# Performance work log

Hardware: AMD Instinct MI355X
Metric: run time of the kernel (lower is better)

## Reference

```python
import jax, jax.numpy as jnp
from jax import lax


D_MODEL = 1024
BATCH = 16
SEQ = 2048
DEPTH = 4

N_EVEN = (DEPTH + 1) // 2
N_ODD = DEPTH // 2
HEAD_DIM = 64
EPS = 1e-6

A_WIDTH = D_MODEL // 2
A_EXPAND = 128
A_HEADS = A_WIDTH // A_EXPAND
A_HEAD_V = A_WIDTH // A_HEADS
A_CHUNK = 32

B_WIDTH = D_MODEL - A_WIDTH
B_HEADS = B_WIDTH // HEAD_DIM
DILATED_PATTERNS = ((128, 1), (512, 4), (2048, 16))
B_QBLOCK = 128
EVEN_IN = 4 * A_WIDTH + 3 * B_WIDTH

C_HEADS = D_MODEL // HEAD_DIM
C_KV_HEADS = 4
C_GROUP = C_HEADS // C_KV_HEADS
C_KV_WIDTH = C_KV_HEADS * HEAD_DIM
CMP_LEN = 32
CMP_STRIDE = 16
CMP_HIDDEN = 2 * HEAD_DIM
SLC_BLOCK = 64
SLC_TOPN = 8
SLC_QBLOCK = 32
WIN = 512
WIN_QBLOCK = 128
ODD_IN = D_MODEL + 6 * C_KV_WIDTH + 3 * C_HEADS

D_FF = -(-8 * D_MODEL // (3 * 256)) * 256


def rms_norm(x, g):
    xf = x.astype(jnp.float32)
    y = xf * lax.rsqrt(jnp.mean(xf * xf, axis=-1, keepdims=True) + EPS)
    return (y * g.astype(jnp.float32)).astype(x.dtype)


def alibi_slopes(n):
    return 2.0 ** (-8.0 * jnp.arange(1, n + 1, dtype=jnp.float32) / n)


def hgrn2(q, f_logit, v, gate, lb, o_gain):
    Bn, S, _ = q.shape
    f32 = jnp.float32
    f = lb + (1.0 - lb) * jax.nn.sigmoid(f_logit.astype(f32))
    log_f = jnp.log(f)
    k = 1.0 - f
    q = jax.nn.silu(q.astype(f32))
    v = v.astype(f32)
    n_chunk = S // A_CHUNK

    def chunks(t, d):
        return t.reshape(Bn, n_chunk, A_CHUNK, A_HEADS, d).transpose(1, 0, 3, 2, 4)

    qc, kc, lc = chunks(q, A_EXPAND), chunks(k, A_EXPAND), chunks(log_f, A_EXPAND)
    vc = chunks(v, A_HEAD_V)
    causal = jnp.tril(jnp.ones((A_CHUNK, A_CHUNK), dtype=bool))[:, :, None]

    def step(state, inp):
        qb, kb, vb, lf = inp
        b = jnp.cumsum(lf, axis=-2)
        b_last = b[..., -1:, :]
        diff = b[..., :, None, :] - b[..., None, :, :]
        decay = jnp.exp(jnp.where(causal, diff, -jnp.inf))
        scores = jnp.einsum('bhtk,bhsk,bhtsk->bhts', qb, kb, decay)
        out = (jnp.einsum('bhts,bhsv->bhtv', scores, vb)
               + jnp.einsum('bhtk,bhkv->bhtv', qb * jnp.exp(b), state))
        new_state = (jnp.exp(b_last)[..., 0, :, None] * state
                     + jnp.einsum('bhsk,bhsv->bhkv', kb * jnp.exp(b_last - b), vb))
        return new_state, out

    state0 = jnp.zeros((Bn, A_HEADS, A_EXPAND, A_HEAD_V), f32)
    _, o = lax.scan(step, state0, (qc, kc, vc, lc))
    o = o.transpose(1, 0, 3, 2, 4).reshape(Bn, S, A_HEADS, A_HEAD_V)
    o = o * lax.rsqrt(jnp.mean(o * o, axis=-1, keepdims=True) + EPS)
    return o.reshape(Bn, S, A_WIDTH) * o_gain.astype(f32) * jax.nn.silu(gate.astype(f32))


def dilated_branch(q, k, v, window, dilation, slopes):
    Bn, H, S, dh = q.shape
    L = S // dilation
    w = window // dilation
    qb = min(B_QBLOCK, L)
    nb = L // qb

    def sub(t):
        return t.reshape(Bn, H, L, dilation, dh).transpose(0, 1, 3, 2, 4)

    pad = ((0, 0), (0, 0), (0, 0), (w, 0), (0, 0))
    kp = jnp.pad(sub(k), pad)
    vp = jnp.pad(sub(v), pad)
    kidx = jnp.arange(nb)[:, None] * qb + jnp.arange(qb + w)[None, :]
    k_band = kp[:, :, :, kidx]
    v_band = vp[:, :, :, kidx]
    q_blk = sub(q).reshape(Bn, H, dilation, nb, qb, dh)
    j = jnp.arange(qb)[:, None] - jnp.arange(qb + w)[None, :] + w
    valid = (j >= 0) & (j <= w) & (kidx[:, None, :] >= w)
    s = (jnp.einsum('bhrnqd,bhrnkd->bhrnqk', q_blk, k_band) * dh ** -0.5
         - slopes[:, None, None, None, None] * (j * dilation).astype(jnp.float32))
    s = jnp.where(valid, s, -jnp.inf)
    m = jnp.max(s, axis=-1, keepdims=True)
    e = jnp.exp(s - m)
    l = jnp.sum(e, axis=-1, keepdims=True)
    o = jnp.einsum('bhrnqk,bhrnkd->bhrnqd', e, v_band) / l
    lse = (m + jnp.log(l))[..., 0]
    o = o.reshape(Bn, H, dilation, L, dh).transpose(0, 1, 3, 2, 4).reshape(Bn, H, S, dh)
    lse = lse.reshape(Bn, H, dilation, L).transpose(0, 1, 3, 2).reshape(Bn, H, S)
    return o, lse


def hybrid_mixer(h, w_in, lb, o_gain, q_gain, k_gain, w_out):
    Bn, S, _ = h.shape
    dt = h.dtype
    proj = h @ w_in
    split_at = [A_WIDTH * i for i in range(1, 5)] + [4 * A_WIDTH + B_WIDTH * i for i in range(1, 3)]
    a_q, a_f, a_i, a_g, b_q, b_k, b_v = jnp.split(proj, split_at, axis=-1)
    a_out = hgrn2(a_q, a_f, a_i, a_g, lb, o_gain)

    def heads(t):
        return t.reshape(Bn, S, B_HEADS, HEAD_DIM).transpose(0, 2, 1, 3).astype(jnp.float32)

    q = rms_norm(heads(b_q), q_gain)
    k = rms_norm(heads(b_k), k_gain)
    v = heads(b_v)
    slopes = alibi_slopes(B_HEADS)
    outs, lses = zip(*[dilated_branch(q, k, v, win, dil, slopes) for (win, dil) in DILATED_PATTERNS])
    wts = jax.nn.softmax(jnp.stack(lses), axis=0)
    b_out = jnp.einsum('nbhs,nbhsd->bshd', wts, jnp.stack(outs)).reshape(Bn, S, B_WIDTH)
    mixed = jnp.concatenate([a_out, b_out], axis=-1).astype(dt)
    return mixed @ w_out


def nsa_mixer(h, w_in, q_gain, k_gain, cmp_pe, cmp_w1, cmp_w2, w_out):
    Bn, S, _ = h.shape
    dt = h.dtype
    f32 = jnp.float32
    scale = HEAD_DIM ** -0.5
    proj = h @ w_in
    q, kc, vc, ks, vs, kw, vw, g = jnp.split(
        proj, [D_MODEL + C_KV_WIDTH * i for i in range(7)], axis=-1)
    q = rms_norm(q.reshape(Bn, S, C_KV_HEADS, C_GROUP, HEAD_DIM)
                 .transpose(0, 2, 3, 1, 4).astype(f32), q_gain)

    def kv_heads(t):
        return t.reshape(Bn, S, C_KV_HEADS, HEAD_DIM).transpose(0, 2, 1, 3).astype(f32)

    kc, vc, ks, vs, kw, vw = (kv_heads(t) for t in (kc, vc, ks, vs, kw, vw))
    ks = rms_norm(ks, k_gain[1])
    kw = rms_norm(kw, k_gain[2])
    gates = jax.nn.sigmoid(g.astype(f32)).reshape(Bn, S, 3, C_KV_HEADS, C_GROUP).transpose(2, 0, 3, 4, 1)[..., None]
    slopes = alibi_slopes(C_HEADS).reshape(C_KV_HEADS, C_GROUP)
    pos = jnp.arange(S)

    n_cmp = (S - CMP_LEN) // CMP_STRIDE + 1
    cidx = jnp.arange(n_cmp)[:, None] * CMP_STRIDE + jnp.arange(CMP_LEN)[None, :]

    def compress(t, pe, w1, w2):
        blocks = t[:, :, cidx] + pe.astype(f32)
        blocks = blocks.reshape(Bn, C_KV_HEADS, n_cmp, CMP_LEN * HEAD_DIM)
        return jax.nn.silu(blocks @ w1.astype(f32)) @ w2.astype(f32)

    k_cmp = rms_norm(compress(kc, cmp_pe[0], cmp_w1[0], cmp_w2[0]), k_gain[0])
    v_cmp = compress(vc, cmp_pe[1], cmp_w1[1], cmp_w2[1])
    dist_c = (pos[:, None] - cidx[:, -1][None, :]).astype(f32)
    s_c = (jnp.einsum('bgjtd,bgnd->bgjtn', q, k_cmp) * scale
           - slopes[None, :, :, None, None] * dist_c)
    s_c = jnp.where(dist_c >= 0, s_c, -jnp.inf)
    m_c = jnp.max(s_c, axis=-1, keepdims=True)
    e_c = jnp.exp(s_c - jnp.where(jnp.isfinite(m_c), m_c, 0.0))
    l_c = jnp.sum(e_c, axis=-1, keepdims=True)
    p_c = e_c / jnp.where(l_c > 0, l_c, 1.0)
    o_cmp = jnp.einsum('bgjtn,bgnd->bgjtd', p_c, v_cmp)

    n_slc = S // SLC_BLOCK
    blk = jnp.arange(n_slc)
    c_start = cidx[:, 0]
    overlap = ((c_start[:, None] < (blk[None, :] + 1) * SLC_BLOCK)
               & (c_start[:, None] + CMP_LEN > blk[None, :] * SLC_BLOCK)).astype(f32)
    importance = jnp.einsum('bgjtn,nm->bgtm', p_c, overlap)
    cur = (pos // SLC_BLOCK)[:, None]
    forced = (blk[None, :] == 0) | (blk[None, :] == cur) | (blk[None, :] == cur - 1)
    score = jnp.where(blk[None, :] > cur, -jnp.inf, jnp.where(forced, jnp.inf, importance))
    n_top = min(SLC_TOPN, n_slc)
    top_s, top_i = lax.top_k(score, n_top)
    top_ok = top_s > -jnp.inf
    k_blocks = ks.reshape(Bn, C_KV_HEADS, n_slc, SLC_BLOCK, HEAD_DIM)
    v_blocks = vs.reshape(Bn, C_KV_HEADS, n_slc, SLC_BLOCK, HEAD_DIM)
    gather = jax.vmap(jax.vmap(lambda tb, idx: tb[idx]))
    n_sel_keys = n_top * SLC_BLOCK

    def sel_block(args):
        qb, ib, okb, tb = args
        kg = gather(k_blocks, ib).reshape(Bn, C_KV_HEADS, SLC_QBLOCK, n_sel_keys, HEAD_DIM)
        vg = gather(v_blocks, ib).reshape(Bn, C_KV_HEADS, SLC_QBLOCK, n_sel_keys, HEAD_DIM)
        kpos = (ib[..., None] * SLC_BLOCK + jnp.arange(SLC_BLOCK)).reshape(Bn, C_KV_HEADS, SLC_QBLOCK, n_sel_keys)
        ok = jnp.broadcast_to(okb[..., None], ib.shape + (SLC_BLOCK,)).reshape(Bn, C_KV_HEADS, SLC_QBLOCK, n_sel_keys)
        dist = tb[:, None] - kpos
        valid = (dist >= 0) & ok
        s = (jnp.einsum('bgjqd,bgqmd->bgjqm', qb, kg) * scale
             - slopes[None, :, :, None, None] * dist[:, :, None].astype(f32))
        s = jnp.where(valid[:, :, None], s, -jnp.inf)
        return jnp.einsum('bgjqm,bgqmd->bgjqd', jax.nn.softmax(s, axis=-1), vg)

    n_qb = S // SLC_QBLOCK
    q_r = q.reshape(Bn, C_KV_HEADS, C_GROUP, n_qb, SLC_QBLOCK, HEAD_DIM).transpose(3, 0, 1, 2, 4, 5)
    i_r = top_i.reshape(Bn, C_KV_HEADS, n_qb, SLC_QBLOCK, n_top).transpose(2, 0, 1, 3, 4)
    ok_r = top_ok.reshape(Bn, C_KV_HEADS, n_qb, SLC_QBLOCK, n_top).transpose(2, 0, 1, 3, 4)
    t_r = pos.reshape(n_qb, SLC_QBLOCK)
    o_slc = lax.map(sel_block, (q_r, i_r, ok_r, t_r)).transpose(1, 2, 3, 0, 4, 5).reshape(
        Bn, C_KV_HEADS, C_GROUP, S, HEAD_DIM)

    pad = ((0, 0), (0, 0), (WIN, 0), (0, 0))
    kw_p = jnp.pad(kw, pad)
    vw_p = jnp.pad(vw, pad)
    band = jnp.arange(WIN_QBLOCK + WIN)

    def win_block(args):
        qb, start = args
        kb = lax.dynamic_slice_in_dim(kw_p, start, WIN_QBLOCK + WIN, axis=2)
        vb = lax.dynamic_slice_in_dim(vw_p, start, WIN_QBLOCK + WIN, axis=2)
        qpos = start + jnp.arange(WIN_QBLOCK)
        kpos = start - WIN + band
        dist = qpos[:, None] - kpos[None, :]
        valid = (dist >= 0) & (dist < WIN) & (kpos[None, :] >= 0)
        s = (jnp.einsum('bgjqd,bgkd->bgjqk', qb, kb) * scale
             - slopes[None, :, :, None, None] * dist.astype(f32))
        s = jnp.where(valid, s, -jnp.inf)
        return jnp.einsum('bgjqk,bgkd->bgjqd', jax.nn.softmax(s, axis=-1), vb)

    n_wb = S // WIN_QBLOCK
    q_w = q.reshape(Bn, C_KV_HEADS, C_GROUP, n_wb, WIN_QBLOCK, HEAD_DIM).transpose(3, 0, 1, 2, 4, 5)
    starts = jnp.arange(n_wb) * WIN_QBLOCK
    o_win = lax.map(win_block, (q_w, starts)).transpose(1, 2, 3, 0, 4, 5).reshape(
        Bn, C_KV_HEADS, C_GROUP, S, HEAD_DIM)

# ... rest of the reference not shown
```

## Files before the change

kernel.hip:

```cpp
#include <hip/hip_runtime.h>
#include <hip/hip_cooperative_groups.h>
#include <cstdio>
#include <cstdint>
#include <cstring>
namespace cg = cooperative_groups;

typedef unsigned short u16;
using bf16x8 = __attribute__((ext_vector_type(8))) short;
using f32x16 = __attribute__((ext_vector_type(16))) float;
using u32x4v = __attribute__((ext_vector_type(4))) unsigned;
#define DI __device__ __forceinline__
#define MFMA32(a, b, c) __builtin_amdgcn_mfma_f32_32x32x16_bf16((a), (b), (c), 0, 0, 0)

#ifndef MK_MULTI
#define MK_MULTI 0
#endif

constexpr int T_ = 32768, S_ = 2048;
constexpr float EPSF = 1e-6f;
constexpr float LOG2E = 1.4426950408889634f, LN2 = 0.6931471805599453f;
constexpr int LD_EVEN = 3584, LD_ODD = 2816, DFF = 2816;
constexpr int NT = 512;
#define LAS __attribute__((address_space(3)))
using f32x4v = __attribute__((ext_vector_type(4))) float;
// ... 127 lines not shown
  constexpr int G8 = 12936;
  const int tid = tidx();
  float rv[8];
  int tile = blockIdx.x;
  asm volatile("" : "+s"(tile));
  if (tile < G8) { const PrepDesc d0 = prep_desc(p, tile); prep_load(d0, tid, rv); }
  for (; tile < G8; tile += gridDim.x) {
    const PrepDesc d = prep_desc(p, tile);
    __syncthreads();
#pragma unroll
    for (int j = 0; j < 8; ++j) sm[((tid >> 6) + 8 * j) * 65 + (tid & 63)] = rv[j];
    __syncthreads();
    if (tile + (int)gridDim.x < G8) { const PrepDesc dn = prep_desc(p, tile + gridDim.x); prep_load(dn, tid, rv); }
    const int nl = tid >> 3, kp = tid & 7;
    const int n = d.tn * 64 + nl;
    int nd = n;
    if (d.mode == 1) nd = (n >> 4) * 32 + (n & 15);
    else if (d.mode == 2) nd = (n >> 4) * 32 + 16 + (n & 15);
    float v[8];
#pragma unroll
    for (int j = 0; j < 8; ++j) v[j] = sm[(kp * 8 + j) * 65 + nl];
    *(uint4*)(d.dst + (size_t)nd * d.K + d.tk * 64 + kp * 8) = pack8(v);
  }
  __syncthreads();
  if (blockIdx.x < 4) {
    const int mi = blockIdx.x;
    const float* pe = p.cmp_pe + (size_t)mi * 2048;
    const float* w1 = p.cmp_w1 + (size_t)mi * 2048 * 128;
    const int tq_ = tidx();
    const int o = tq_ & 127, half = tq_ >> 7;
    float a0 = 0.f, a1 = 0.f, a2 = 0.f, a3 = 0.f;
    for (int k = half * 512; k < half * 512 + 512; k += 4) {
      a0 += pe[k] * w1[(size_t)k * 128 + o]; a1 += pe[k + 1] * w1[(size_t)(k + 1) * 128 + o];
      a2 += pe[k + 2] * w1[(size_t)(k + 2) * 128 + o]; a3 += pe[k + 3] * w1[(size_t)(k + 3) * 128 + o];
    }
    sm[tq_] = (a0 + a1) + (a2 + a3);
    __syncthreads();
    if (tq_ < 128) p.c1[mi * 128 + tq_] = (sm[tq_] + sm[tq_ + 128]) + (sm[tq_ + 256] + sm[tq_ + 384]);
    __syncthreads();
  }
  if (blockIdx.x == 4 || (gridDim.x <= 4 && blockIdx.x == 0)) {
    for (int c = tidx(); c < 512; c += NT) {
      float l0 = p.hy_lb[c], l1 = p.hy_lb[512 + c];
      float mx = fmaxf(l0, l1); float e0 = __expf(l0 - mx), e1 = __expf(l1 - mx); float inv = 1.f / (e0 + e1);
      float p0 = e0 * inv, p1 = e1 * inv;
      p.lb[c] = p0 - p0; p.lb[512 + c] = (p0 + p1) - p0;
    }
  }
}

DI void rmsnorm_phase(const float* x, const float* __restrict__ g, u16* h) {
  const int t_ = tidx();
  const int wave = t_ >> 6, lane = t_ & 63;
  for (int row = blockIdx.x * 8 + wave; row < T_; row += gridDim.x * 8) {
    const float4* xr = (const float4*)(x + (size_t)row * 1024);
    float4 v[4]; float ss = 0.f;
#pragma unroll
    for (int j = 0; j < 4; ++j) { v[j] = xr[lane + 64 * j]; ss += v[j].x * v[j].x + v[j].y * v[j].y + v[j].z * v[j].z + v[j].w * v[j].w; }
#pragma unroll
    for (int off = 32; off >= 1; off >>= 1) ss += __shfl_xor(ss, off);
    const float rs = rsqrtf(ss * (1.f / 1024.f) + EPSF);
#pragma unroll
    for (int j = 0; j < 4; ++j) {
      float4 gg = ((const float4*)g)[lane + 64 * j];
      uint2 o; o.x = pack2(v[j].x * rs * gg.x, v[j].y * rs * gg.y); o.y = pack2(v[j].z * rs * gg.z, v[j].w * rs * gg.w);
      *(uint2*)(h + (size_t)row * 1024 + (lane + 64 * j) * 4) = o;
    }
  }
}

DI int lds_byte(int r, int c) { const int st = (r >> 4) * 2 + (c >> 5), rr = r & 15, cc = c & 31, ob = rr * 64 + cc * 2; return st * 1024 + (ob ^ (((ob >> 9) & 1) << 5)); }
DI void stage_rc(int b, int& R, int& C) { const int st = b / 1024, sb = b % 1024, swz = sb ^ (((sb >> 9) & 1) << 5); R = (st >> 1) * 16 + swz / 64; C = (st & 1) * 32 + (swz % 64) / 2; }

template <int EPI>
DI void gemm_phase(const u16* A, const u16* Bt, const int K, const int nN, u16* outb, const int ldc, const float* res, float* outf, char* smem) {
  constexpr int HTB = 16384;
  const int tid = tidx();
  const int wid = tid >> 6, lane = tid & 63, wr = wid >> 2, wc = wid & 3, fr = lane & 15, fq = lane >> 4;
  const int nM = 128, nwg = nM * nN, nt = K / 64;
  int sR0, sC0, sR1, sC1; stage_rc(tid * 16, sR0, sC0); stage_rc(tid * 16 + 8192, sR1, sC1);
  const unsigned vo0 = (unsigned)((sR0 * K + sC0) * 2), vo1 = (unsigned)((sR1 * K + sC1) * 2);
#define SA_(b, h) (smem + ((b) * 2 + (h)) * HTB)
#define SB_(b, h) (smem + (4 + (b) * 2 + (h)) * HTB)
#define STAGE(P, BASE, br, kt) do { const char* _g = (const char*)((BASE) + (size_t)(br) * K + (size_t)(kt) * 64); \
    unsigned _o0 = vo0, _o1 = vo1; asm volatile("" : "+v"(_o0), "+v"(_o1)); \
    __builtin_amdgcn_global_load_lds((const unsigned*)(_g + _o0), (LAS unsigned*)((P) + tid * 16), 16, 0, 0); \
    __builtin_amdgcn_global_load_lds((const unsigned*)(_g + _o1), (LAS unsigned*)((P) + tid * 16 + 8192), 16, 0, 0); } while (0)
#define LDA(dst, b, h) _Pragma("unroll") for (int m = 0; m < 4; ++m) _Pragma("unroll") for (int k = 0; k < 2; ++k) \
    dst[m][k] = *(const bf16x8*)(SA_(b, h) + lds_byte(wr * 64 + m * 16 + fr, k * 32 + fq * 8))
#define LDB(dst, b, h) _Pragma("unroll") for (int n = 0; n < 2; ++n) _Pragma("unroll") for (int k = 0; k < 2; ++k) \
    dst[n][k] = *(const bf16x8*)(SB_(b, h) + lds_byte(wc * 32 + n * 16 + fr, k * 32 + fq * 8))
#define MMA(ai, bj, At_, Bx_) do { __builtin_amdgcn_s_setprio(1); \
    _Pragma("unroll") for (int m = 0; m < 4; ++m) _Pragma("unroll") for (int n = 0; n < 2; ++n) _Pragma("unroll") for (int k = 0; k < 2; ++k) \
      acc[ai][bj][m][n] = __builtin_amdgcn_mfma_f32_16x16x32_bf16(Bx_[n][k], At_[m][k], acc[ai][bj][m][n], 0, 0, 0); \
    __builtin_amdgcn_s_setprio(0); } while (0)
#define WAIT_V(n) asm volatile("s_waitcnt vmcnt(" #n ")" ::: "memory")
#define WAIT_L(n) asm volatile("s_waitcnt lgkmcnt(" #n ")" ::: "memory")
#define BAR __builtin_amdgcn_s_barrier()
#define SCHED __builtin_amdgcn_sched_barrier(0)
  auto tile_of = [&](long Lq, int& brow_, int& bcol_, int& pn_) {
    int wgid = (int)Lq;
    { const int q = nwg / 8, r = nwg % 8, xcd = wgid % 8, off = wgid / 8; wgid = (xcd < r ? xcd * (q + 1) : r * (q + 1) + (xcd - r) * q) + off; }
    const int nig = 8 * nN, gid = wgid / nig, fm = gid * 8, gsz = (nM - fm) < 8 ? (nM - fm) : 8;
    const int pm = fm + ((wgid % nig) % gsz);
    pn_ = (wgid % nig) / gsz; brow_ = pm * 256; bcol_ = pn_ * 256;
  };
#define STAGE7(br_, bc_) do { STAGE(SB_(0, 0), Bt, bc_, 0); STAGE(SA_(0, 0), A, br_, 0); STAGE(SB_(0, 1), Bt, (bc_) + 128, 0); STAGE(SA_(0, 1), A, (br_) + 128, 0); \
    STAGE(SB_(1, 0), Bt, bc_, 1); STAGE(SA_(1, 0), A, br_, 1); STAGE(SB_(1, 1), Bt, (bc_) + 128, 1); } while (0)
  long L = blockIdx.x;
  bool have = L < nwg;
  int brow = 0, bcol = 0, pn = 0;
  __syncthreads();
  if (have) { tile_of(L, brow, bcol, pn); STAGE7(brow, bcol); }
  while (have) {
    f32x4v acc[2][2][4][2];
#pragma unroll
    for (int a = 0; a < 2; ++a)
#pragma unroll
      for (int b = 0; b < 2; ++b)
#pragma unroll
// ... 83 lines not shown
  const int vs = item & 3, h = (item >> 2) & 3, b = item >> 4;
  const int tg = tid & 3, kch = tid >> 2;
  const int sv = tid >> 5, vv = tid & 31;
  const float lbv = p.lb[li * 512 + h * 128 + kch];
  const u16* base = p.proj + (size_t)b * S_ * LD_EVEN;
  const u16* pq = base + (size_t)(4 * tg) * LD_EVEN + h * 128 + kch;
  const u16* pv = base + (size_t)sv * LD_EVEN + 1024 + h * 128 + vs * 32 + vv;
  struct HRegs { unsigned q0, q1, q2, q3, f0, f1, f2, f3, v; };
  auto hload = [&](int c, HRegs& r) {
    const u16* pq2 = pq + (size_t)c * 16 * LD_EVEN;
    r.q0 = pq2[0]; r.q1 = pq2[LD_EVEN]; r.q2 = pq2[2 * LD_EVEN]; r.q3 = pq2[3 * LD_EVEN];
    r.f0 = pq2[512]; r.f1 = pq2[LD_EVEN + 512]; r.f2 = pq2[2 * LD_EVEN + 512]; r.f3 = pq2[3 * LD_EVEN + 512];
    r.v = pv[(size_t)c * 16 * LD_EVEN];
  };
  HRegs ra, rb;
  hload(0, ra); hload(1, rb);
  f32x4v S0 = {0.f, 0.f, 0.f, 0.f}, S1 = {0.f, 0.f, 0.f, 0.f};
  const f32x4v z4 = {0.f, 0.f, 0.f, 0.f};
  __syncthreads();
  constexpr int HBUF = 16896;
  auto prep = [&](const HRegs& rr, int par) {
    u16* Qt_ = (u16*)(smem + par * HBUF); u16* Kt_ = Qt_ + 16 * 136; u16* Kh_ = Kt_ + 16 * 136; u16* Vt_ = Kh_ + 128 * 24; float* Pc_ = (float*)(Vt_ + 32 * 24);
    float qv[4], kv[4], cs[4];
    const unsigned rq[4] = {rr.q0, rr.q1, rr.q2, rr.q3}, rf[4] = {rr.f0, rr.f1, rr.f2, rr.f3};
    float cp = 1.f;
#pragma unroll
    for (int i = 0; i < 4; ++i) {
      const float f = lbv + (1.f - lbv) * fsigmoid(__uint_as_float(rf[i] << 16));
      cp *= f; cs[i] = cp; kv[i] = 1.f - f; qv[i] = fsilu(__uint_as_float(rq[i] << 16));
    }
    const int bl = lane & ~3;
    const float t0 = __shfl(cp, bl), t1 = __shfl(cp, bl + 1), t2 = __shfl(cp, bl + 2), t3 = __shfl(cp, bl + 3);
    const float pre = (tg > 0 ? t0 : 1.f) * (tg > 1 ? t1 : 1.f) * (tg > 2 ? t2 : 1.f);
    const float PC = (t0 * t1) * (t2 * t3);
    float kh[4];
#pragma unroll
    for (int i = 0; i < 4; ++i) {
      const float P = fmaxf(pre * cs[i], 1e-30f);
      const float rP = __builtin_amdgcn_rcpf(P);
      const int t = 4 * tg + i;
      Qt_[t * 136 + kch] = f2bf(qv[i] * P);
      const float kr = kv[i] * rP;
      Kt_[t * 136 + kch] = f2bf(kr);
      kh[i] = kr * PC;
    }
    uint2 k2; k2.x = pack2(kh[0], kh[1]); k2.y = pack2(kh[2], kh[3]);
    *(uint2*)(Kh_ + kch * 24 + 4 * tg) = k2;
    if (tg == 0) Pc_[kch] = PC;
    Vt_[vv * 24 + sv] = (u16)rr.v;
  };
  auto mfma = [&](int par) {
    const u16* Qt_ = (const u16*)(smem + par * HBUF); const u16* Kt_ = Qt_ + 16 * 136; const u16* Kh_ = Kt_ + 16 * 136; const u16* Vt_ = Kh_ + 128 * 24;
    const float* Pc_ = (const float*)(Vt_ + 32 * 24);
    float* Op_ = (float*)(smem + 2 * HBUF) + par * 2048;
    const uint2 v2 = *(const uint2*)(Vt_ + (16 * vt + fr) * 24 + 4 * fq);
    const bf16x8 vb = as_bf16x8(make_uint4(v2.x, v2.y, 0u, 0u));
    const u16* qrow = Qt_ + fr * 136 + 32 * kk + 4 * fq;
    const uint2 qa = *(const uint2*)qrow, qb = *(const uint2*)(qrow + 16);
    const bf16x8 qfrag = as_bf16x8(make_uint4(qa.x, qa.y, qb.x, qb.y));
    const bf16x8 sfrag = as_bf16x8(make_uint4(pack2(S0[0], S0[1]), pack2(S0[2], S0[3]), pack2(S1[0], S1[1]), pack2(S1[2], S1[3])));
    f32x4v acc = MFMA16(qfrag, sfrag, z4);
    if (kk == 0) {
      f32x4v sa = z4;
#pragma unroll
      for (int ks = 0; ks < 4; ++ks) {
        const bf16x8 kf = *(const bf16x8*)(Kt_ + fr * 136 + 32 * ks + 8 * fq);
        const bf16x8 qf2 = *(const bf16x8*)(Qt_ + fr * 136 + 32 * ks + 8 * fq);
        sa = MFMA16(kf, qf2, sa);
      }
#pragma unroll
      for (int j = 0; j < 4; ++j) sa[j] = (4 * fq + j <= fr) ? sa[j] : 0.f;
      const bf16x8 afrag = as_bf16x8(make_uint4(pack2(sa[0], sa[1]), pack2(sa[2], sa[3]), 0u, 0u));
      acc = MFMA16(afrag, vb, acc);
    }
#pragma unroll
    for (int j = 0; j < 4; ++j) Op_[(w * 16 + 4 * fq + j) * 16 + fr] = acc[j];
    const float* pc0 = Pc_ + 32 * kk + 4 * fq;
#pragma unroll
    for (int j = 0; j < 4; ++j) { S0[j] *= pc0[j]; S1[j] *= pc0[16 + j]; }
    const uint2 h0 = *(const uint2*)(Kh_ + (32 * kk + fr) * 24 + 4 * fq);
    const uint2 h1v = *(const uint2*)(Kh_ + (32 * kk + 16 + fr) * 24 + 4 * fq);
    S0 = MFMA16(as_bf16x8(make_uint4(h0.x, h0.y, 0u, 0u)), vb, S0);
    S1 = MFMA16(as_bf16x8(make_uint4(h1v.x, h1v.y, 0u, 0u)), vb, S1);
  };
  auto reduce = [&](int c, int par) {
    const float* Op_ = (const float*)(smem + 2 * HBUF) + par * 2048;
    const int t = tid >> 5, v = tid & 31, vtt = v >> 4, vl = v & 15;
    float o = 0.f;
#pragma unroll
    for (int q = 0; q < 4; ++q) o += Op_[((2 * q + vtt) * 16 + t) * 16 + vl];
    p.hbuf[(size_t)(b * S_ + c * 16 + t) * 1024 + h * 128 + vs * 32 + v] = f2bf(o);
  };
  prep(ra, 0); hload(2, ra);
  __syncthreads();
#pragma unroll 1
  for (int c = 0; c < 128; c += 2) {
    mfma(0);
    prep(rb, 1); if (c + 3 < 128) hload(c + 3, rb);
    __syncthreads();
    reduce(c, 0);
    mfma(1);
    if (c + 2 < 128) { prep(ra, 0); if (c + 4 < 128) hload(c + 4, ra); }
    __syncthreads();
    reduce(c + 1, 1);
  }
  __syncthreads();
}

DI void load_q(const u16* qrow, const float* __restrict__ gain, int hh, bf16x8 (&qf)[4]) {
  float f[4][8]; float ss = 0.f;
#pragma unroll
  for (int kk = 0; kk < 4; ++kk) {
    uint4 raw = *(const uint4*)(qrow + kk * 16 + hh * 8);
    unpack8(raw, f[kk]);
#pragma unroll
    for (int j = 0; j < 8; ++j) ss += f[kk][j] * f[kk][j];
  }
  ss += __shfl_xor(ss, 32);
  const float rs = rsqrtf(ss * (1.f / 64.f) + EPSF) * (0.125f * LOG2E);
#pragma unroll
  for (int kk = 0; kk < 4; ++kk) {
#pragma unroll
    for (int j = 0; j < 8; ++j) f[kk][j] *= rs * gain[kk * 16 + hh * 8 + j];
    qf[kk] = as_bf16x8(pack8(f[kk]));
  }
}

constexpr int VS = 68;
constexpr int KVBUF = 18432;
template <int NTH> struct KVRegs { u32x4v r[NTH == 256 ? 4 : 2]; };
DI void kv_ld2(const u16* src, size_t stride, int ra, int rb, int rlo, int rhi, int dp, u32x4v& x0, u32x4v& x1) {
  const u32x4v z = {0u, 0u, 0u, 0u};
  x0 = z; x1 = z;
  if (ra >= rlo && ra < rhi) x0 = *(const u32x4v*)(src + (size_t)ra * stride + dp * 8);
  if (rb >= rlo && rb < rhi) x1 = *(const u32x4v*)(src + (size_t)rb * stride + dp * 8);
}
template <int NTH>
DI void kv_load(int tid, const u16* kb, const u16* vb, size_t stride, int r0, int rlo, int rhi, KVRegs<NTH>& rg) {
  const int dp = tid & 7, kq = (tid & 255) >> 3;
  if (NTH == 256) {
    kv_ld2(kb, stride, r0 + kq, r0 + kq + 32, rlo, rhi, dp, rg.r[0], rg.r[1]);
    kv_ld2(vb, stride, r0 + 2 * kq, r0 + 2 * kq + 1, rlo, rhi, dp, rg.r[2], rg.r[3]);
  } else {
    if (tid < 256) kv_ld2(kb, stride, r0 + kq, r0 + kq + 32, rlo, rhi, dp, rg.r[0], rg.r[1]);
    else kv_ld2(vb, stride, r0 + 2 * kq, r0 + 2 * kq + 1, rlo, rhi, dp, rg.r[0], rg.r[1]);
  }
}
DI void k_store1(u32x4v x, int key, int dp, const float* __restrict__ kgain, u16* Ks) {
  uint4 kv = make_uint4(x[0], x[1], x[2], x[3]);
  if (kgain) {
    float f[8]; unpack8(kv, f);
    float ss = 0.f;
#pragma unroll
    for (int e = 0; e < 8; ++e) ss += f[e] * f[e];
    ss += __shfl_xor(ss, 1); ss += __shfl_xor(ss, 2); ss += __shfl_xor(ss, 4);
    const float rs = rsqrtf(ss * (1.f / 64.f) + EPSF);
#pragma unroll
// ... 108 lines not shown
  const int tile = idx16 / d, resid = idx16 % d;
  const int st0 = (d >= 2 && tile == 0) ? 2 : 0;
  const int u0 = tile * 128;
  const int uq = u0 + 32 * w + lr; const int tq = uq * d + resid;
  const u16* prow = p.proj + (size_t)(b * S_ + tq) * LD_EVEN;
  bf16x8 qf[4];
  load_q(prow + 2048 + hb * 64, p.hy_qg + li * 64, hh, qf);
  const float slope2 = fexp2(-(float)(hb + 1)) * LOG2E;
  const float sk = slope2 * (float)d;
  const u16* kb = p.proj + (size_t)(b * S_ + resid) * LD_EVEN + 2560 + hb * 64;
  const u16* vb = kb + 512;
  const size_t stride = (size_t)d * LD_EVEN;
  const float* kg = p.hy_kg + li * 64;
  f32x16 o[2]; o[0] = zero16(); o[1] = zero16();
  float m = -1e30f, l = 0.f;
  const int uw = u0 + 32 * w;
  KVRegs<256> rg;
  kv_load<256>(tid, kb, vb, stride, u0 - 128 + 64 * st0, 0, 1 << 30, rg);
  __syncthreads();
  kv_store<256>(tid, rg, kg, (u16*)(kvb + (st0 & 1) * KVBUF), (u16*)(kvb + (st0 & 1) * KVBUF) + 64 * 72);
  kv_load<256>(tid, kb, vb, stride, u0 - 64 + 64 * st0, 0, 1 << 30, rg);
  __syncthreads();
#pragma unroll 1
  for (int st = st0; st < 4; ++st) {
    const int ub = u0 - 128 + 64 * st;
    u16* Ks = (u16*)(kvb + (st & 1) * KVBUF); u16* Vts = Ks + 64 * 72;
    if (st + 1 < 4) { u16* Kn = (u16*)(kvb + ((st + 1) & 1) * KVBUF); kv_store<256>(tid, rg, kg, Kn, Kn + 64 * 72); }
    if (st + 2 < 4) kv_load<256>(tid, kb, vb, stride, ub + 128, 0, 1 << 30, rg);
    if (ub + 63 >= 0 && ub <= uw + 31 && ub + 63 >= uw - 128) {
      const int lim = uq - ub;
      const int lower = max(lim - 128, -ub);
      const float sb = slope2 * (float)(ub * d + resid) + sk * (float)(4 * hh);
      flash_stage(qf, Ks, Vts, o, m, l, lane, sk, sb, lower, lim);
    }
    __syncthreads();
  }
  const float lt = l + __shfl_xor(l, 32);
  const float inv = 1.f / lt;
  const size_t trow = (size_t)br * T_ + (size_t)b * S_ + tq;
  if (hh == 0) p.lse[trow * 8 + hb] = (m + log2f(lt)) * LN2;
  u16* orow = p.obr + trow * 512 + hb * 64;
#pragma unroll
  for (int dt = 0; dt < 2; ++dt)
#pragma unroll
    for (int q4 = 0; q4 < 4; ++q4) {
      uint2 ov; ov.x = pack2(o[dt][4 * q4] * inv, o[dt][4 * q4 + 1] * inv); ov.y = pack2(o[dt][4 * q4 + 2] * inv, o[dt][4 * q4 + 3] * inv);
      *(uint2*)(orow + dt * 32 + 8 * q4 + 4 * hh) = ov;
    }
}

DI void post_even_phase(const Params& p, int li) {
  const int tid = tidx();
  const int rsel = tid >> 7, c8 = tid & 127;
  for (int it = blockIdx.x; it < T_ / 4; it += gridDim.x) {
    const int t = it * 4 + rsel;
    const int c = c8 * 8;
    float val[8];
    if (c8 < 64) {
      uint4 raw = *(const uint4*)(p.hbuf + (size_t)t * 1024 + c);
      float o[8]; unpack8(raw, o);
      float ss = 0.f;
#pragma unroll
      for (int j = 0; j < 8; ++j) ss += o[j] * o[j];
      ss += __shfl_xor(ss, 1); ss += __shfl_xor(ss, 2); ss += __shfl_xor(ss, 4); ss += __shfl_xor(ss, 8);
      const float rs = rsqrtf(ss * (1.f / 128.f) + EPSF);
      uint4 graw = *(const uint4*)(p.proj + (size_t)t * LD_EVEN + 1536 + c);
      float gt[8]; unpack8(graw, gt);
#pragma unroll
      for (int j = 0; j < 8; ++j) val[j] = o[j] * rs * p.hy_og[li * 512 + c + j] * fsilu(gt[j]);
    } else {
      const int cb = c - 512, hb = cb >> 6;
      float l0 = p.lse[((size_t)0 * T_ + t) * 8 + hb], l1 = p.lse[((size_t)1 * T_ + t) * 8 + hb], l2 = p.lse[((size_t)2 * T_ + t) * 8 + hb];
      const float mx = fmaxf(l0, fmaxf(l1, l2));
      float w0 = __expf(l0 - mx), w1 = __expf(l1 - mx), w2 = __expf(l2 - mx);
      const float inv = 1.f / (w0 + w1 + w2);
      w0 *= inv; w1 *= inv; w2 *= inv;
      float a[8], bq[8], cq[8];
      unpack8(*(const uint4*)(p.obr + ((size_t)0 * T_ + t) * 512 + cb), a);
      unpack8(*(const uint4*)(p.obr + ((size_t)1 * T_ + t) * 512 + cb), bq);
      unpack8(*(const uint4*)(p.obr + ((size_t)2 * T_ + t) * 512 + cb), cq);
#pragma unroll
      for (int j = 0; j < 8; ++j) val[j] = w0 * a[j] + w1 * bq[j] + w2 * cq[j];
    }
    *(uint4*)(p.hbuf + (size_t)t * 1024 + c) = pack8(val);
  }
}

DI void compress_item(const Params& p, int li, int pairitem, char* smem) {
  const int tfull = tidx();
  const int half = tfull >> 8, tid = tfull & 255;
  const int item = pairitem * 2 + half;
  u16* hs = (u16*)(smem + half * 17408);
  float* outs = (float*)(smem + half * 17408 + 32 * 136 * 2);
  const int lane = tid & 63, w = tid >> 6, lr = lane & 31, hh = lane >> 5;
  const int nt = item & 3, g = (item >> 2) & 3, b = (item >> 4) & 15, kv = item >> 8;
  const int n = nt * 32 + lr; const int nc = n > 126 ? 126 : n;
  const int col = 1024 + kv * 256 + g * 64;
  const u16* arow = p.proj + (size_t)(b * S_ + 16 * nc) * LD_ODD + col;
  const u16* w1t = p.wt_c1 + (size_t)(li * 2 + kv) * 128 * 2048 + (size_t)(32 * w + lr) * 2048;
  f32x16 acc = zero16();
#pragma unroll 16
  for (int ks = 0; ks < 128; ++ks) {
    const int lidx = ks >> 2, dd = (ks & 3) * 16 + hh * 8;
    const bf16x8 a = as_bf16x8(*(const uint4*)(arow + (size_t)lidx * LD_ODD + dd));
    const bf16x8 bb = as_bf16x8(*(const uint4*)(w1t + ks * 16 + hh * 8));
    acc = MFMA32(a, bb, acc);
  }
  const float cb = p.c1[(li * 2 + kv) * 128 + 32 * w + lr];
  __syncthreads();
#pragma unroll
  for (int i = 0; i < 16; ++i) {
    const int r = (i & 3) + 8 * (i >> 2) + 4 * hh;
    hs[r * 136 + 32 * w + lr] = f2bf(fsilu(acc[i] + cb));
  }
  __syncthreads();
  if (w < 2) {
    const u16* w2t = p.wt_c2 + (size_t)(li * 2 + kv) * 64 * 128 + (size_t)(w * 32 + lr) * 128;
    f32x16 a2 = zero16();
#pragma unroll
    for (int kk = 0; kk < 8; ++kk) {
      const bf16x8 a = *(const bf16x8*)(hs + lr * 136 + kk * 16 + hh * 8);
      const bf16x8 bb = as_bf16x8(*(const uint4*)(w2t + kk * 16 + hh * 8));
      a2 = MFMA32(a, bb, a2);
    }
#pragma unroll
    for (int i = 0; i < 16; ++i) {
      const int r = (i & 3) + 8 * (i >> 2) + 4 * hh;
      outs[r * 65 + w * 32 + lr] = a2[i];
    }
  }
  __syncthreads();
  {
    const int r = tid >> 3, c8 = tid & 7;
    float v[8]; float ss = 0.f;
#pragma unroll
    for (int j = 0; j < 8; ++j) { v[j] = outs[r * 65 + c8 * 8 + j]; ss += v[j] * v[j]; }
    ss += __shfl_xor(ss, 1); ss += __shfl_xor(ss, 2); ss += __shfl_xor(ss, 4);
    if (kv == 0) {
      const float rs = rsqrtf(ss * (1.f / 64.f) + EPSF);
#pragma unroll
      for (int j = 0; j < 8; ++j) v[j] *= rs * p.nsa_kg[(li * 3 + 0) * 64 + c8 * 8 + j];
    }
    const int nn = nt * 32 + r;
    if (nn >= 127) {
#pragma unroll
      for (int j = 0; j < 8; ++j) v[j] = 0.f;
    }
    u16* dst = (kv == 0 ? p.kcmp : p.vcmp) + ((size_t)(b * 4 + g) * 128 + nn) * 64 + c8 * 8;
    *(uint4*)dst = pack8(v);
  }
  __syncthreads();
}

DI void nsa_knorm_phase(const Params& p, int li) {
  const int tid = tidx();
  for (int u = blockIdx.x * NT + tid; u < T_ * 64; u += gridDim.x * NT) {
    const int piece = u & 7, head = (u >> 3) & 3, br = (u >> 5) & 1, row = u >> 6;
    u16* ptr = p.proj + (size_t)row * LD_ODD + 1536 + br * 512 + head * 64 + piece * 8;
    float f[8]; unpack8(*(const uint4*)ptr, f);
    float ss = 0.f;
#pragma unroll
    for (int e = 0; e < 8; ++e) ss += f[e] * f[e];
    ss += __shfl_xor(ss, 1); ss += __shfl_xor(ss, 2); ss += __shfl_xor(ss, 4);
    const float rs = rsqrtf(ss * (1.f / 64.f) + EPSF);
    const float* kg = p.nsa_kg + (li * 3 + 1 + br) * 64 + piece * 8;
#pragma unroll
    for (int e = 0; e < 8; ++e) f[e] *= rs * kg[e];
    *(uint4*)ptr = pack8(f);
  }
}

DI void nsa_item(const Params& p, int li, int item, char* smem) {
  float* impA = (float*)(smem + 2 * KVBUF);
  float* impB = impA + 8192;
  float* imp = impB + 8192;
  unsigned* selm = (unsigned*)(imp + 64 * 33);
  const int tid = tidx(), lane = tid & 63, wv = tid >> 6, lr = lane & 31, hh = lane >> 5;
  const int w = wv & 3, half = wv >> 2;
  const int tt = item & 31, g = (item >> 5) & 3, b = item >> 7;
  const int t0 = tt * 64; const int cur = t0 >> 6;
  const int hd = g * 4 + w;
  const int tokl = 32 * half + lr;
  const int tq = t0 + tokl;
  const u16* pb = p.proj + (size_t)b * S_ * LD_ODD;
  const u16* prow = pb + (size_t)tq * LD_ODD;
  bf16x8 qf[4];
  load_q(prow + g * 256 + w * 64, p.nsa_qg + li * 64, hh, qf);
  const float slope2 = fexp2(-0.5f * (float)(hd + 1)) * LOG2E;
  const float g0 = fsigmoid(bf2f(prow[2560 + 0 + g * 4 + w]));
  const float g1 = fsigmoid(bf2f(prow[2560 + 16 + g * 4 + w]));
  const float g2 = fsigmoid(bf2f(prow[2560 + 32 + g * 4 + w]));
  f32x16 ot[2]; ot[0] = zero16(); ot[1] = zero16();
  {
    const u16* kb = p.kcmp + (size_t)(b * 4 + g) * 128 * 64;
    const u16* vb = p.vcmp + (size_t)(b * 4 + g) * 128 * 64;
    const float sk = 16.f * slope2;
    const int limc = min((tq - 31) >> 4, 126);
    const int nst = (1024 > t0) ? 1 : 2;
    {
      KVRegs<512> rg0;
      kv_load<512>(tid, kb, vb, 64, 0, 0, 128, rg0);
      __syncthreads();
      kv_store<512>(tid, rg0, nullptr, (u16*)smem, (u16*)smem + 64 * 72);
      if (nst > 1) {
        kv_load<512>(tid, kb, vb, 64, 64, 0, 128, rg0);
        kv_store<512>(tid, rg0, nullptr, (u16*)(smem + KVBUF), (u16*)(smem + KVBUF) + 64 * 72);
      }
    }
    __syncthreads();
    float m = -1e30f, l = 0.f;
#pragma unroll
    for (int st = 0; st < 2; ++st) {
      if (st >= nst) continue;
      const u16* Ks = (const u16*)(smem + st * KVBUF);
      f32x16 s[2]; float mx;
      const float sb = slope2 * (float)(1024 * st + 31) + sk * (float)(4 * hh);
      score_stage(qf, Ks, lane, sk, sb, 0, limc - 64 * st, s, mx);
      const float mn = fmaxf(m, mx);
      float ls = 0.f;
#pragma unroll
      for (int sub = 0; sub < 2; ++sub)
#pragma unroll
        for (int i = 0; i < 16; ++i) ls += fexp2(s[sub][i] - mn);
      l = l * fexp2(m - mn) + ls;
      m = mn;
    }
    const float lt = l + __shfl_xor(l, 32);
    const float inv = lt > 0.f ? 1.f / lt : 0.f;
    f32x16 o[2]; o[0] = zero16(); o[1] = zero16();
#pragma unroll
    for (int st = 0; st < 2; ++st) {
      if (st >= nst) {
#pragma unroll
        for (int G = 0; G < 16; ++G) {
          if ((G & 1) == hh) { impA[(w * 64 + tokl) * 32 + 16 * st + G] = 0.f; impB[(w * 64 + tokl) * 32 + 16 * st + G] = 0.f; }
        }
        continue;
      }
      const u16* Ks = (const u16*)(smem + st * KVBUF); const u16* Vts = Ks + 64 * 72;
      f32x16 s[2]; float mx;
      const float sb = slope2 * (float)(1024 * st + 31) + sk * (float)(4 * hh);
      score_stage(qf, Ks, lane, sk, sb, 0, limc - 64 * st, s, mx);
#pragma unroll
      for (int sub = 0; sub < 2; ++sub)
#pragma unroll
        for (int i = 0; i < 16; ++i) s[sub][i] = fexp2(s[sub][i] - m) * inv;
#pragma unroll
      for (int sub = 0; sub < 2; ++sub)
#pragma unroll
        for (int q4 = 0; q4 < 4; ++q4) {
          const int G = 16 * st + 8 * sub + 2 * q4 + hh;
          impA[(w * 64 + tokl) * 32 + G] = (s[sub][4 * q4] + s[sub][4 * q4 + 1]) + (s[sub][4 * q4 + 2] + s[sub][4 * q4 + 3]);
          impB[(w * 64 + tokl) * 32 + G] = s[sub][4 * q4 + 3];
        }
      pv_stage(s, Vts, o, lane);
    }
#pragma unroll
    for (int dt = 0; dt < 2; ++dt)
#pragma unroll
      for (int i = 0; i < 16; ++i) ot[dt][i] += g0 * o[dt][i];
  }
  const u16* kbs = pb + 1536 + g * 64; const u16* vbs = pb + 1792 + g * 64;
  KVRegs<512> rg;
  kv_load<512>(tid, kbs, vbs, LD_ODD, 0, 0, S_, rg);
  __syncthreads();
  for (int idx = tid; idx < 2048; idx += NT) {
    const int tok = idx >> 5, mm = idx & 31;
    float a = 0.f;
#pragma unroll
    for (int ww = 0; ww < 4; ++ww) a += impA[(ww * 64 + tok) * 32 + mm] + (mm > 0 ? impB[(ww * 64 + tok) * 32 + mm - 1] : 0.f);
    imp[tok * 33 + mm] = a;
  }
  __syncthreads();
  float* ots = impA + tid;
#pragma unroll
  for (int dt = 0; dt < 2; ++dt)
#pragma unroll
    for (int i = 0; i < 16; ++i) ots[(dt * 16 + i) * NT] = ot[dt][i];
  {
    const int tok = tid >> 3, sub8 = tid & 7;
    unsigned sel = 1u | (1u << cur) | (cur > 0 ? (1u << (cur - 1)) : 0u);
    const int cnt = __popc(sel);
    float cv[4];
#pragma unroll
    for (int e = 0; e < 4; ++e) cv[e] = imp[tok * 33 + sub8 * 4 + e];
    for (int r = cnt; r < 8; ++r) {
      float bv = -1.f; int bi = 64;
#pragma unroll
      for (int e = 0; e < 4; ++e) {
        const int mm = sub8 * 4 + e;
        const bool ok = (mm <= cur) && !((sel >> mm) & 1u);
        if (ok && cv[e] > bv) { bv = cv[e]; bi = mm; }
      }
#pragma unroll
      for (int off = 1; off < 8; off <<= 1) {
        const float ov = __shfl_xor(bv, off); const int oi = __shfl_xor(bi, off);
        if (ov > bv || (ov == bv && oi < bi)) { bv = ov; bi = oi; }
      }
      if (bi < 64) sel |= 1u << bi;
    }
    if (sub8 == 0) selm[tok] = sel;
  }
  __syncthreads();
  const unsigned myMask = selm[tokl];
  unsigned uni = 0u;
#pragma unroll 8
  for (int i = 0; i < 64; ++i) uni |= selm[i];
  {
    f32x16 o[2]; o[0] = zero16(); o[1] = zero16();
    float m = -1e30f, l = 0.f;
    const float* kg = nullptr;
    unsigned rem = uni & (uni - 1u);
    int mb = 0;
    int mbn = rem ? __builtin_ctz(rem) : -1;
    kv_store<512>(tid, rg, kg, (u16*)smem, (u16*)smem + 64 * 72);
    if (mbn >= 0) kv_load<512>(tid, kbs, vbs, LD_ODD, 64 * mbn, 0, S_, rg);
    __syncthreads();
    int par = 0;
#pragma unroll 1
    while (true) {
      u16* Ks = (u16*)(smem + par * KVBUF); u16* Vts = Ks + 64 * 72;
      int mbn2 = -1;
      if (mbn >= 0) {
// ... 174 lines not shown
```

Measured before the change: 6.632 ms.

## Prefetch rows in norm phases, deepen hgrn pipeline, remap NSA lanes and pad LDS

The RMSNorm and post-even phases now software-prefetch the next row's inputs into registers while the current row is processed, and they hoist the gain loads out of the loop. The HGRN2 chunk loop switches from 2 to 4 staging buffers and processes two chunks per sync, so the barrier count halves. NSA importance buffers are padded to a stride of 33 to avoid LDS bank conflicts, and the head/token lane mapping is changed so one wave covers all 4 heads. The changes risk higher register and LDS use, and the NSA remap changes which lanes share shuffles and MFMA rows, so correctness depends on code not shown.

```diff
diff --git a/kernel.hip b/kernel.hip
--- a/kernel.hip
+++ b/kernel.hip
@@ -203,20 +203,38 @@
 DI void rmsnorm_phase(const float* x, const float* __restrict__ g, u16* h) {
   const int t_ = tidx();
   const int wave = t_ >> 6, lane = t_ & 63;
-  for (int row = blockIdx.x * 8 + wave; row < T_; row += gridDim.x * 8) {
+  const int stride = gridDim.x * 8;
+  int row = blockIdx.x * 8 + wave;
+  float4 v[4], nv[4];
+  float4 gg[4];
+#pragma unroll
+  for (int j = 0; j < 4; ++j) gg[j] = ((const float4*)g)[lane + 64 * j];
+  if (row < T_) {
     const float4* xr = (const float4*)(x + (size_t)row * 1024);
-    float4 v[4]; float ss = 0.f;
-#pragma unroll
-    for (int j = 0; j < 4; ++j) { v[j] = xr[lane + 64 * j]; ss += v[j].x * v[j].x + v[j].y * v[j].y + v[j].z * v[j].z + v[j].w * v[j].w; }
+#pragma unroll
+    for (int j = 0; j < 4; ++j) v[j] = xr[lane + 64 * j];
+  }
+  while (row < T_) {
+    const int nrow = row + stride;
+    if (nrow < T_) {
+      const float4* xr = (const float4*)(x + (size_t)nrow * 1024);
+#pragma unroll
+      for (int j = 0; j < 4; ++j) nv[j] = xr[lane + 64 * j];
+    }
+    float ss = 0.f;
+#pragma unroll
+    for (int j = 0; j < 4; ++j) ss += v[j].x * v[j].x + v[j].y * v[j].y + v[j].z * v[j].z + v[j].w * v[j].w;
 #pragma unroll
     for (int off = 32; off >= 1; off >>= 1) ss += __shfl_xor(ss, off);
     const float rs = rsqrtf(ss * (1.f / 1024.f) + EPSF);
 #pragma unroll
     for (int j = 0; j < 4; ++j) {
-      float4 gg = ((const float4*)g)[lane + 64 * j];
-      uint2 o; o.x = pack2(v[j].x * rs * gg.x, v[j].y * rs * gg.y); o.y = pack2(v[j].z * rs * gg.z, v[j].w * rs * gg.w);
+      uint2 o; o.x = pack2(v[j].x * rs * gg[j].x, v[j].y * rs * gg[j].y); o.y = pack2(v[j].z * rs * gg[j].z, v[j].w * rs * gg[j].w);
       *(uint2*)(h + (size_t)row * 1024 + (lane + 64 * j) * 4) = o;
     }
+#pragma unroll
+    for (int j = 0; j < 4; ++j) v[j] = nv[j];
+    row = nrow;
   }
 }
 
@@ -406,7 +424,7 @@
   auto mfma = [&](int par) {
     const u16* Qt_ = (const u16*)(smem + par * HBUF); const u16* Kt_ = Qt_ + 16 * 136; const u16* Kh_ = Kt_ + 16 * 136; const u16* Vt_ = Kh_ + 128 * 24;
     const float* Pc_ = (const float*)(Vt_ + 32 * 24);
-    float* Op_ = (float*)(smem + 2 * HBUF) + par * 2048;
+    float* Op_ = (float*)(smem + 4 * HBUF) + par * 2048;
     const uint2 v2 = *(const uint2*)(Vt_ + (16 * vt + fr) * 24 + 4 * fq);
     const bf16x8 vb = as_bf16x8(make_uint4(v2.x, v2.y, 0u, 0u));
     const u16* qrow = Qt_ + fr * 136 + 32 * kk + 4 * fq;
@@ -438,25 +456,26 @@
     S1 = MFMA16(as_bf16x8(make_uint4(h1v.x, h1v.y, 0u, 0u)), vb, S1);
   };
   auto reduce = [&](int c, int par) {
-    const float* Op_ = (const float*)(smem + 2 * HBUF) + par * 2048;
+    const float* Op_ = (const float*)(smem + 4 * HBUF) + par * 2048;
     const int t = tid >> 5, v = tid & 31, vtt = v >> 4, vl = v & 15;
     float o = 0.f;
 #pragma unroll
     for (int q = 0; q < 4; ++q) o += Op_[((2 * q + vtt) * 16 + t) * 16 + vl];
     p.hbuf[(size_t)(b * S_ + c * 16 + t) * 1024 + h * 128 + vs * 32 + v] = f2bf(o);
   };
-  prep(ra, 0); hload(2, ra);
+  prep(ra, 0); prep(rb, 1); hload(2, ra); hload(3, rb);
   __syncthreads();
 #pragma unroll 1
-  for (int c = 0; c < 128; c += 2) {
-    mfma(0);
-    prep(rb, 1); if (c + 3 < 128) hload(c + 3, rb);
+  for (int P = 0; P < 64; P += 2) {
+    mfma(0); mfma(1);
+    prep(ra, 2); prep(rb, 3);
+    if (P + 2 < 64) { hload(2 * P + 4, ra); hload(2 * P + 5, rb); }
     __syncthreads();
-    reduce(c, 0);
-    mfma(1);
-    if (c + 2 < 128) { prep(ra, 0); if (c + 4 < 128) hload(c + 4, ra); }
+    reduce(2 * P, 0); reduce(2 * P + 1, 1);
+    mfma(2); mfma(3);
+    if (P + 2 < 64) { prep(ra, 0); prep(rb, 1); if (P + 3 < 64) { hload(2 * P + 6, ra); hload(2 * P + 7, rb); } }
     __syncthreads();
-    reduce(c + 1, 1);
+    reduce(2 * P + 2, 2); reduce(2 * P + 3, 3);
   }
   __syncthreads();
 }
@@ -671,37 +690,57 @@
 DI void post_even_phase(const Params& p, int li) {
   const int tid = tidx();
   const int rsel = tid >> 7, c8 = tid & 127;
-  for (int it = blockIdx.x; it < T_ / 4; it += gridDim.x) {
-    const int t = it * 4 + rsel;
-    const int c = c8 * 8;
-    float val[8];
-    if (c8 < 64) {
-      uint4 raw = *(const uint4*)(p.hbuf + (size_t)t * 1024 + c);
-      float o[8]; unpack8(raw, o);
+  const int c = c8 * 8;
+  const int nit = T_ / 4, step = gridDim.x;
+  int it = blockIdx.x;
+  if (c8 < 64) {
+    float og[8];
+#pragma unroll
+    for (int j = 0; j < 8; ++j) og[j] = p.hy_og[li * 512 + c + j];
+    u32x4v raw = {0u, 0u, 0u, 0u}, graw = {0u, 0u, 0u, 0u}, nraw = raw, ngraw = raw;
+    if (it < nit) { const int t = it * 4 + rsel; raw = *(const u32x4v*)(p.hbuf + (size_t)t * 1024 + c); graw = *(const u32x4v*)(p.proj + (size_t)t * LD_EVEN + 1536 + c); }
+    while (it < nit) {
+      const int t = it * 4 + rsel, itn = it + step;
+      if (itn < nit) { const int tn = itn * 4 + rsel; nraw = *(const u32x4v*)(p.hbuf + (size_t)tn * 1024 + c); ngraw = *(const u32x4v*)(p.proj + (size_t)tn * LD_EVEN + 1536 + c); }
+      float o[8], gt[8], val[8];
+      unpack8(make_uint4(raw[0], raw[1], raw[2], raw[3]), o); unpack8(make_uint4(graw[0], graw[1], graw[2], graw[3]), gt);
       float ss = 0.f;
 #pragma unroll
       for (int j = 0; j < 8; ++j) ss += o[j] * o[j];
       ss += __shfl_xor(ss, 1); ss += __shfl_xor(ss, 2); ss += __shfl_xor(ss, 4); ss += __shfl_xor(ss, 8);
       const float rs = rsqrtf(ss * (1.f / 128.f) + EPSF);
-      uint4 graw = *(const uint4*)(p.proj + (size_t)t * LD_EVEN + 1536 + c);
-      float gt[8]; unpack8(graw, gt);
-#pragma unroll
-      for (int j = 0; j < 8; ++j) val[j] = o[j] * rs * p.hy_og[li * 512 + c + j] * fsilu(gt[j]);
-    } else {
-      const int cb = c - 512, hb = cb >> 6;
-      float l0 = p.lse[((size_t)0 * T_ + t) * 8 + hb], l1 = p.lse[((size_t)1 * T_ + t) * 8 + hb], l2 = p.lse[((size_t)2 * T_ + t) * 8 + hb];
+#pragma unroll
+      for (int j = 0; j < 8; ++j) val[j] = o[j] * rs * og[j] * fsilu(gt[j]);
+      *(uint4*)(p.hbuf + (size_t)t * 1024 + c) = pack8(val);
+      raw = nraw; graw = ngraw; it = itn;
+    }
+  } else {
+    const int cb = c - 512, hb = cb >> 6;
+    float l0 = 0.f, l1 = 0.f, l2 = 0.f, nl0 = 0.f, nl1 = 0.f, nl2 = 0.f;
+    u32x4v a4 = {0u, 0u, 0u, 0u}, b4 = a4, c4 = a4, na4 = a4, nb4 = a4, nc4 = a4;
+    if (it < nit) {
+      const size_t t = (size_t)(it * 4 + rsel);
+      l0 = p.lse[(t) * 8 + hb]; l1 = p.lse[((size_t)T_ + t) * 8 + hb]; l2 = p.lse[((size_t)2 * T_ + t) * 8 + hb];
+      a4 = *(const u32x4v*)(p.obr + t * 512 + cb); b4 = *(const u32x4v*)(p.obr + ((size_t)T_ + t) * 512 + cb); c4 = *(const u32x4v*)(p.obr + ((size_t)2 * T_ + t) * 512 + cb);
+    }
+    while (it < nit) {
+      const int t = it * 4 + rsel, itn = it + step;
+      if (itn < nit) {
+        const size_t tn = (size_t)(itn * 4 + rsel);
+        nl0 = p.lse[(tn) * 8 + hb]; nl1 = p.lse[((size_t)T_ + tn) * 8 + hb]; nl2 = p.lse[((size_t)2 * T_ + tn) * 8 + hb];
+        na4 = *(const u32x4v*)(p.obr + tn * 512 + cb); nb4 = *(const u32x4v*)(p.obr + ((size_t)T_ + tn) * 512 + cb); nc4 = *(const u32x4v*)(p.obr + ((size_t)2 * T_ + tn) * 512 + cb);
+      }
       const float mx = fmaxf(l0, fmaxf(l1, l2));
       float w0 = __expf(l0 - mx), w1 = __expf(l1 - mx), w2 = __expf(l2 - mx);
       const float inv = 1.f / (w0 + w1 + w2);
       w0 *= inv; w1 *= inv; w2 *= inv;
-      float a[8], bq[8], cq[8];
-      unpack8(*(const uint4*)(p.obr + ((size_t)0 * T_ + t) * 512 + cb), a);
-      unpack8(*(const uint4*)(p.obr + ((size_t)1 * T_ + t) * 512 + cb), bq);
-      unpack8(*(const uint4*)(p.obr + ((size_t)2 * T_ + t) * 512 + cb), cq);
+      float a[8], bq[8], cq[8], val[8];
+      unpack8(make_uint4(a4[0], a4[1], a4[2], a4[3]), a); unpack8(make_uint4(b4[0], b4[1], b4[2], b4[3]), bq); unpack8(make_uint4(c4[0], c4[1], c4[2], c4[3]), cq);
 #pragma unroll
       for (int j = 0; j < 8; ++j) val[j] = w0 * a[j] + w1 * bq[j] + w2 * cq[j];
-    }
-    *(uint4*)(p.hbuf + (size_t)t * 1024 + c) = pack8(val);
+      *(uint4*)(p.hbuf + (size_t)t * 1024 + c) = pack8(val);
+      l0 = nl0; l1 = nl1; l2 = nl2; a4 = na4; b4 = nb4; c4 = nc4; it = itn;
+    }
   }
 }
 
@@ -791,15 +830,15 @@
 
 DI void nsa_item(const Params& p, int li, int item, char* smem) {
   float* impA = (float*)(smem + 2 * KVBUF);
-  float* impB = impA + 8192;
-  float* imp = impB + 8192;
+  float* impB = impA + 8448;
+  float* imp = impB + 8448;
   unsigned* selm = (unsigned*)(imp + 64 * 33);
   const int tid = tidx(), lane = tid & 63, wv = tid >> 6, lr = lane & 31, hh = lane >> 5;
-  const int w = wv & 3, half = wv >> 2;
+  const int w = lr & 3;
   const int tt = item & 31, g = (item >> 5) & 3, b = item >> 7;
   const int t0 = tt * 64; const int cur = t0 >> 6;
   const int hd = g * 4 + w;
-  const int tokl = 32 * half + lr;
+  const int tokl = 8 * wv + (lr >> 2);
   const int tq = t0 + tokl;
   const u16* pb = p.proj + (size_t)b * S_ * LD_ODD;
   const u16* prow = pb + (size_t)tq * LD_ODD;
@@ -852,7 +891,7 @@
       if (st >= nst) {
 #pragma unroll
         for (int G = 0; G < 16; ++G) {
-          if ((G & 1) == hh) { impA[(w * 64 + tokl) * 32 + 16 * st + G] = 0.f; impB[(w * 64 + tokl) * 32 + 16 * st + G] = 0.f; }
+          if ((G & 1) == hh) { impA[(w * 64 + tokl) * 33 + 16 * st + G] = 0.f; impB[(w * 64 + tokl) * 33 + 16 * st + G] = 0.f; }
         }
         continue;
       }
@@ -869,8 +908,8 @@
 #pragma unroll
         for (int q4 = 0; q4 < 4; ++q4) {
           const int G = 16 * st + 8 * sub + 2 * q4 + hh;
-          impA[(w * 64 + tokl) * 32 + G] = (s[sub][4 * q4] + s[sub][4 * q4 + 1]) + (s[sub][4 * q4 + 2] + s[sub][4 * q4 + 3]);
-          impB[(w * 64 + tokl) * 32 + G] = s[sub][4 * q4 + 3];
+          impA[(w * 64 + tokl) * 33 + G] = (s[sub][4 * q4] + s[sub][4 * q4 + 1]) + (s[sub][4 * q4 + 2] + s[sub][4 * q4 + 3]);
+          impB[(w * 64 + tokl) * 33 + G] = s[sub][4 * q4 + 3];
         }
       pv_stage(s, Vts, o, lane);
     }
@@ -887,7 +926,7 @@
     const int tok = idx >> 5, mm = idx & 31;
     float a = 0.f;
 #pragma unroll
-    for (int ww = 0; ww < 4; ++ww) a += impA[(ww * 64 + tok) * 32 + mm] + (mm > 0 ? impB[(ww * 64 + tok) * 32 + mm - 1] : 0.f);
+    for (int ww = 0; ww < 4; ++ww) a += impA[(ww * 64 + tok) * 33 + mm] + (mm > 0 ? impB[(ww * 64 + tok) * 33 + mm - 1] : 0.f);
     imp[tok * 33 + mm] = a;
   }
   __syncthreads();
```

After: 6.529 ms. No clear change (-1.6%).
